# Kernel optimization log

Hardware: AMD Instinct MI355X
Metric: run time of the kernel (lower is better)

Reference implementation:

```python
"""Four-layer hybrid bidirectional encoder trunk.

Layer pattern (DEPTH=4): [A+B] -> [C] -> [A+B] -> [C], each token-mixer sub-layer
followed by a ConvFFN channel mixer.
  A: windowed grouped-query attention (|t-s|<=128) with per-head sink logit, banded blocks.
  B: LongNet-style dilated sliding-window attention, head groups (w,d) in
     {(128,1),(512,4),(2048,16)}, keys gathered by stride, group outputs merged by
     softmax-denominator weights.
  C: differential attention (two softmax maps, learned lambda, per-head RMSNorm).
All softmax heads use ALiBi (-m_h*|t-s|). Every sub-layer: sandwich RMSNorm with
adaLN shift/scale (pre) and gate (post) from the conditioning vector c.

Inputs: x (BATCH, SEQ, D_MODEL), c (BATCH, D_MODEL) + stacked per-layer parameters.
Output: (BATCH, SEQ, D_MODEL).
"""
import math
import jax
import jax.numpy as jnp
from jax import lax

D_MODEL = 2048
BATCH = 2
SEQ = 4096
DEPTH = 4

HEAD_DIM = 128
N_MIX_HEADS = D_MODEL // HEAD_DIM
A_Q_HEADS = N_MIX_HEADS // 4
A_KV_HEADS = max(1, A_Q_HEADS // 2)
A_GROUP = A_Q_HEADS // A_KV_HEADS
A_RADIUS = 128
B_PAIRS = ((128, 1), (512, 4), (2048, 16))
B_N_GROUPS = len(B_PAIRS)
B_HEADS_PER_GROUP = (N_MIX_HEADS - A_Q_HEADS) // B_N_GROUPS
B_KV_HEADS = B_HEADS_PER_GROUP
AB_IN_WIDTH = HEAD_DIM * (A_Q_HEADS + 2 * A_KV_HEADS + B_N_GROUPS * B_HEADS_PER_GROUP + 2 * B_KV_HEADS)
AB_OUT_WIDTH = HEAD_DIM * (A_Q_HEADS + B_HEADS_PER_GROUP)
C_HEADS = D_MODEL // (2 * HEAD_DIM)
C_IN_WIDTH = 3 * D_MODEL
D_FF = (D_MODEL * 43 // 16 + 127) // 128 * 128
CONV_WIDTH = 3
QBLOCK = 128
EPS = 1e-6
NEG_INF = -1e30
N_EVEN = (DEPTH + 1) // 2
N_ODD = DEPTH // 2


def rms_norm(x, g):
    xf = x.astype(jnp.float32)
    y = xf * lax.rsqrt(jnp.mean(xf * xf, axis=-1, keepdims=True) + EPS)
    return (y * g.astype(jnp.float32)).astype(x.dtype)


def alibi_slopes(n):
    return 2.0 ** (-8.0 * jnp.arange(1, n + 1, dtype=jnp.float32) / n)


def banded_attention(q, k, v, radius, slopes, step, sink=None):
    """Bidirectional band attention |i-j|<=radius in blocks of `radius` queries.
    q: (Z, L, Hk, G, Dh); k, v: (Z, L, Hk, Dh); slopes/sink: (Hk, G).
    ALiBi distance = step*|i-j|. Returns out (Z, L, Hk, G, Dh), log-denominator (Z, L, Hk, G)."""
    z, length, hk, g, dh = q.shape
    nb = -(-length // radius)
    pad = nb * radius - length
    qb = jnp.pad(q, ((0, 0), (0, pad), (0, 0), (0, 0), (0, 0))).reshape(z, nb, radius, hk, g, dh)
    kv_pad = ((0, 0), (radius, radius + pad), (0, 0), (0, 0))

    def windows(t):
        tb = jnp.pad(t, kv_pad).reshape(z, nb + 2, radius, hk, dh)
        return jnp.concatenate([tb[:, :-2], tb[:, 1:-1], tb[:, 2:]], axis=2)

    kw, vw = windows(k), windows(v)
    s = jnp.einsum('znqhgd,znkhd->znhgqk', qb, kw).astype(jnp.float32) * (dh ** -0.5)
    qpos = jnp.arange(nb * radius).reshape(nb, radius)
    kpos = jnp.arange(nb)[:, None] * radius - radius + jnp.arange(3 * radius)[None, :]
    dist = jnp.abs(kpos[:, None, :] - qpos[:, :, None])
    valid = (dist <= radius) & (kpos >= 0)[:, None, :] & (kpos < length)[:, None, :]
    bias = -(slopes.astype(jnp.float32)[None, :, :, None, None]
             * (step * dist).astype(jnp.float32)[:, None, None])
    s = jnp.where(valid[:, None, None], s + bias, NEG_INF)
    m = s.max(axis=-1)
    if sink is not None:
        sk = sink.astype(jnp.float32)[None, None, :, :, None]
        m = jnp.maximum(m, sk)
    p = jnp.exp(s - m[..., None])
    den = p.sum(axis=-1)
    if sink is not None:
        den = den + jnp.exp(sk - m)
    o = jnp.einsum('znhgqk,znkhd->znqhgd', p.astype(v.dtype), vw).astype(jnp.float32)
    den_t = jnp.transpose(den, (0, 1, 4, 2, 3))
    lse_t = jnp.transpose(m + jnp.log(den), (0, 1, 4, 2, 3))
    o = (o / den_t[..., None]).reshape(z, nb * radius, hk, g, dh)[:, :length]
    lse = lse_t.reshape(z, nb * radius, hk, g)[:, :length]
    return o.astype(q.dtype), lse


def fold_stride(t, d):
    b, s = t.shape[0], t.shape[1]
    rest = t.shape[2:]
    t = jnp.moveaxis(t.reshape((b, s // d, d) + rest), 2, 1)
    return t.reshape((b * d, s // d) + rest)


def unfold_stride(t, d, b):
    l = t.shape[1]
    rest = t.shape[2:]
    t = jnp.moveaxis(t.reshape((b, d, l) + rest), 1, 2)
    return t.reshape((b, l * d) + rest)


def local_dilated_mixer(h, w_in, w_out, sink):
    """Mixers A and B as parallel head groups of one combined projection."""
    b, s, _ = h.shape
    proj = h @ w_in
    sizes = [A_Q_HEADS * HEAD_DIM, A_KV_HEADS * HEAD_DIM, A_KV_HEADS * HEAD_DIM,
             B_N_GROUPS * B_HEADS_PER_GROUP * HEAD_DIM, B_KV_HEADS * HEAD_DIM, B_KV_HEADS * HEAD_DIM]
    idx = [sum(sizes[:i + 1]) for i in range(len(sizes) - 1)]
    qa, ka, va, qb, kb, vb = jnp.split(proj, idx, axis=-1)
    slopes = alibi_slopes(N_MIX_HEADS)

    qa = qa.reshape(b, s, A_KV_HEADS, A_GROUP, HEAD_DIM)
    ka = ka.reshape(b, s, A_KV_HEADS, HEAD_DIM)
    va = va.reshape(b, s, A_KV_HEADS, HEAD_DIM)
    oa, _ = banded_attention(qa, ka, va, A_RADIUS, slopes[:A_Q_HEADS].reshape(A_KV_HEADS, A_GROUP), 1,
                             sink=sink.reshape(A_KV_HEADS, A_GROUP))
    oa = oa.reshape(b, s, A_Q_HEADS * HEAD_DIM)

    qb = qb.reshape(b, s, B_N_GROUPS, B_HEADS_PER_GROUP, HEAD_DIM)
    kb = kb.reshape(b, s, B_KV_HEADS, HEAD_DIM)
    vb = vb.reshape(b, s, B_KV_HEADS, HEAD_DIM)
    outs, lses = [], []
    for gi, (window, dil) in enumerate(B_PAIRS):
        radius = window // (2 * dil)
        start = A_Q_HEADS + gi * B_HEADS_PER_GROUP
        sl = slopes[start:start + B_HEADS_PER_GROUP][:, None]
        o, lse = banded_attention(fold_stride(qb[:, :, gi], dil)[:, :, :, None, :],
                                  fold_stride(kb, dil), fold_stride(vb, dil), radius, sl, dil)
        outs.append(unfold_stride(o[:, :, :, 0], dil, b))
        lses.append(unfold_stride(lse[..., 0], dil, b))
    wts = jax.nn.softmax(jnp.stack(lses, axis=0), axis=0)
    ob = jnp.sum(wts[..., None] * jnp.stack(outs, axis=0).astype(jnp.float32), axis=0)
    ob = ob.astype(h.dtype).reshape(b, s, B_HEADS_PER_GROUP * HEAD_DIM)
    return jnp.concatenate([oa, ob], axis=-1) @ w_out


def diff_attention(h, w_in, w_out, lam_params, subln_g, lambda_init):
    """Mixer C: dense bidirectional differential attention, swept in query blocks."""
    b, s, _ = h.shape
    q, k, v = jnp.split(h @ w_in, 3, axis=-1)
    q = q.reshape(b, s, C_HEADS, 2, HEAD_DIM)
    k = k.reshape(b, s, C_HEADS, 2, HEAD_DIM)
    v = v.reshape(b, s, C_HEADS, 2 * HEAD_DIM)
    lp = lam_params.astype(jnp.float32)
    lam = jnp.exp(jnp.sum(lp[0] * lp[1])) - jnp.exp(jnp.sum(lp[2] * lp[3])) + lambda_init
    slopes = alibi_slopes(C_HEADS)
    nb = s // QBLOCK
    qblocks = jnp.moveaxis(q.reshape(b, nb, QBLOCK, C_HEADS, 2, HEAD_DIM), 1, 0)
    kpos = jnp.arange(s)
    scale = HEAD_DIM ** -0.5

    def block(args):
        qblk, start = args
        sc = jnp.einsum('bqhjd,bkhjd->bhjqk', qblk, k).astype(jnp.float32) * scale
        qpos = start + jnp.arange(QBLOCK)
        dist = jnp.abs(qpos[:, None] - kpos[None, :]).astype(jnp.float32)
        sc = sc - slopes[None, :, None, None, None] * dist
        a = jax.nn.softmax(sc, axis=-1)
        attn = a[:, :, 0] - lam * a[:, :, 1]
        return jnp.einsum('bhqk,bkhe->bqhe', attn.astype(v.dtype), v)

    o = lax.map(block, (qblocks, jnp.arange(nb) * QBLOCK))
    o = jnp.moveaxis(o, 0, 1).reshape(b, s, C_HEADS, 2 * HEAD_DIM)
    o = rms_norm(o, subln_g) * (1.0 - lambda_init)
    return o.reshape(b, s, D_MODEL) @ w_out


def conv_ffn(h, w_up, conv_w, conv_b, w_down):
    """Gated MLP with centred depthwise conv (width 3) on the activated branch."""
    gate, up = jnp.split(h @ w_up, 2, axis=-1)
    gp = jnp.pad(gate, ((0, 0), (1, 1), (0, 0)))
    gate = gp[:, :-2] * conv_w[0] + gp[:, 1:-1] * conv_w[1] + gp[:, 2:] * conv_w[2] + conv_b
    return (jax.nn.gelu(gate, approximate=True) * up) @ w_down


def setup_inputs(seed: int = 0) -> dict:
    key = jax.random.key(seed)
    ks = jax.random.split(key, 16)

    def nrm(k, shape, scale):
        return jax.random.normal(k, shape, jnp.float32) * scale

    return {
        "x": nrm(ks[0], (BATCH, SEQ, D_MODEL), 1.0),
        "c": nrm(ks[1], (BATCH, D_MODEL), 1.0),
        "ada_w": nrm(ks[2], (DEPTH, D_MODEL, 6 * D_MODEL), D_MODEL ** -0.5),
        "ada_b": nrm(ks[3], (DEPTH, 6 * D_MODEL), 0.02),
        "norm_g": 1.0 + nrm(ks[4], (DEPTH, 4, D_MODEL), 0.02),
        "ab_w_in": nrm(ks[5], (N_EVEN, D_MODEL, AB_IN_WIDTH), D_MODEL ** -0.5),
        "ab_w_out": nrm(ks[6], (N_EVEN, AB_OUT_WIDTH, D_MODEL), AB_OUT_WIDTH ** -0.5),
        "a_sink": nrm(ks[7], (N_EVEN, A_Q_HEADS), 0.5),
        "c_w_in": nrm(ks[8], (N_ODD, D_MODEL, C_IN_WIDTH), D_MODEL ** -0.5),
        "c_w_out": nrm(ks[9], (N_ODD, D_MODEL, D_MODEL), D_MODEL ** -0.5),
        "c_lambda": nrm(ks[10], (N_ODD, 4, HEAD_DIM), 0.1),
        "c_subln_g": 1.0 + nrm(ks[11], (N_ODD, 2 * HEAD_DIM), 0.02),
        "ffn_w_up": nrm(ks[12], (DEPTH, D_MODEL, 2 * D_FF), D_MODEL ** -0.5),
        "ffn_conv_w": nrm(ks[13], (DEPTH, CONV_WIDTH, D_FF), CONV_WIDTH ** -0.5),
        "ffn_conv_b": nrm(ks[14], (DEPTH, D_FF), 0.02),
        "ffn_w_down": nrm(ks[15], (DEPTH, D_FF, D_MODEL), D_FF ** -0.5),
    }


def reference(x, c, ada_w, ada_b, norm_g, ab_w_in, ab_w_out, a_sink, c_w_in, c_w_out,
              c_lambda, c_subln_g, ffn_w_up, ffn_conv_w, ffn_conv_b, ffn_w_down):
    cond = jax.nn.silu(c)
    for layer in range(DEPTH):
        mod = cond @ ada_w[layer] + ada_b[layer]
        sh1, sc1, g1, sh2, sc2, g2 = [m[:, None, :] for m in jnp.split(mod, 6, axis=-1)]
        h = rms_norm(x, norm_g[layer, 0]) * (1.0 + sc1) + sh1
        j = layer // 2
        if layer % 2 == 0:
            y = local_dilated_mixer(h, ab_w_in[j], ab_w_out[j], a_sink[j])
        else:
            lambda_init = 0.8 - 0.6 * math.exp(-0.3 * layer)
            y = diff_attention(h, c_w_in[j], c_w_out[j], c_lambda[j], c_subln_g[j], lambda_init)
        x = x + g1 * rms_norm(y, norm_g[layer, 1])
        h = rms_norm(x, norm_g[layer, 2]) * (1.0 + sc2) + sh2
        y = conv_ffn(h, ffn_w_up[layer], ffn_conv_w[layer], ffn_conv_b[layer], ffn_w_down[layer])
        x = x + g2 * rms_norm(y, norm_g[layer, 3])
    return x
```

## Files before the change

### kernel.hip

```cpp
#include <hip/hip_runtime.h>
#include <cstdio>
#include <cstdint>
namespace pg8 {
#define PG8_LAS __attribute__((address_space(3)))
typedef unsigned short bf16_t;
typedef short bf16x8 __attribute__((ext_vector_type(8)));
typedef float f32x4 __attribute__((ext_vector_type(4)));
typedef unsigned u32x4 __attribute__((ext_vector_type(4)));
constexpr int BM = 256, BK = 64, HALF = 128, HTB = HALF * BK * 2  , STAGE_BYTES = 8 * HTB, NXCD = 8, WGM = 8;

__host__ __device__ __forceinline__ int lds_byte(int r, int c) { const int st = (r >> 4) * 2 + (c >> 5), rr = r & 15, cc = c & 31, ob = rr * 64 + cc * 2; return st * 1024 + (ob ^ (((ob >> 9) & 1) << 5)); }
__host__ __device__ __forceinline__ void stage_rc(int b, int& R, int& C) { const int st = b / 1024, sb = b % 1024, swz = sb ^ (((sb >> 9) & 1) << 5); R = (st >> 1) * 16 + swz / 64; C = (st & 1) * 32 + (swz % 64) / 2; }
__host__ __device__ __forceinline__ int perm32(int rho) { const int n = rho >> 4, i = rho & 15; return 8 * (i >> 2) + 4 * n + (i & 3); }

struct Unit { int pm, pn; };
struct Gemm { const bf16_t* A; const bf16_t* Bt; int M, N, K; };

struct StaticOrder {
    int nM, nN, nwg, G, c;
    __host__ __device__ void init(int M, int N, int G_, int c_) { nM = M / BM; nN = N / BM; nwg = nM * nN; G = G_; c = c_; }
    __host__ __device__ bool next(int i, Unit& u) const {
        const long L = (long)i * G + c; if (L >= nwg) return false;
        int wgid = (int)L; { const int q = nwg / NXCD, r = nwg % NXCD, xcd = wgid % NXCD, off = wgid / NXCD; wgid = (xcd < r ? xcd * (q + 1) : r * (q + 1) + (xcd - r) * q) + off; }
        const int nig = WGM * nN, gid = wgid / nig, fm = gid * WGM, gsz = (nM - fm) < WGM ? (nM - fm) : WGM;
// ... 37 lines not shown
                        v0 = (f32x4){a.x, a.y, b.x, b.y}; v1 = (f32x4){c.x, c.y, d.x, d.y}; }
                    v0 = v0 * sc; v1 = v1 * sc; u32x4 w; w.x = cvt_pk_bf16(v0[0], v0[1]); w.y = cvt_pk_bf16(v0[2], v0[3]); w.z = cvt_pk_bf16(v1[0], v1[1]); w.w = cvt_pk_bf16(v1[2], v1[3]);
                    *(u32x4*)(rowp + bj * HALF) = w; } }
    }
};
struct EpiF32 {
    static constexpr bool PERM = false, AFTER_DRAIN = false;
    float* C; int ldc; const float* bias;
    __device__ __forceinline__ void operator()(const f32x4 (&acc)[2][2][4][2], const Unit& u, int wr, int wc, int fr, int fq) const {
        const int row0 = u.pm * BM + wr * 64 + fr, col0 = u.pn * BM + wc * 32 + 4 * fq;
        f32x4 bv[2][2];
#pragma unroll
        for (int bj = 0; bj < 2; ++bj)
#pragma unroll
            for (int n = 0; n < 2; ++n) bv[bj][n] = bias ? *(const f32x4*)(bias + col0 + bj * HALF + n * 16) : (f32x4){0.f, 0.f, 0.f, 0.f};
#pragma unroll
        for (int ai = 0; ai < 2; ++ai)
#pragma unroll
            for (int m = 0; m < 4; ++m) { float* rowp = C + (size_t)(row0 + ai * HALF + m * 16) * ldc + col0;
#pragma unroll
                for (int bj = 0; bj < 2; ++bj)
#pragma unroll
                    for (int n = 0; n < 2; ++n) *(f32x4*)(rowp + bj * HALF + n * 16) = acc[ai][bj][m][n] + bv[bj][n]; }
    }
};
template <class Epi, class Sched, bool ALIGN_EPI = false, bool SP2 = false>
__device__ __forceinline__ void gemm_phase(PG8_LAS unsigned char* lds, const Gemm g, const Sched& S, const Epi& E) {
    int tid_ = threadIdx.x; asm volatile("" : "+v"(tid_));
    const int tid = tid_, wid = __builtin_amdgcn_readfirstlane(tid >> 6), lane = tid & 63, wr = wid >> 2, wc = wid & 3, fr = lane & 15, fq = lane >> 4;
    const int K = g.K, nt = K / BK;
    unsigned voffA[2], voffB[2];
#pragma unroll
    for (int i = 0; i < 2; ++i) { int R, C; stage_rc(tid * 16 + i * 8192, R, C); const int Rb = Epi::PERM ? ((R & ~31) + perm32(R & 31)) : R;
        voffA[i] = (unsigned)(R * K + C) * 2u; voffB[i] = (unsigned)(Rb * K + C) * 2u; }
    const size_t kstep = (size_t)(BK * 2);
    const size_t hstep = (size_t)HALF * K * 2;
    const size_t tstep = 2 * hstep;
    const unsigned ldsw = (unsigned)wid * 1024u;
    const int aoff = lds_byte(wr * 64 + fr, fq * 8), boff = lds_byte(wc * 32 + fr, fq * 8);
#define PG8_SA(b, h) (((b) * 2 + (h)) * HTB)
#define PG8_SB(b, h) ((4 + (b) * 2 + (h)) * HTB)
#define PG8_STAGE(bufoff, gbase, voff) do { _Pragma("unroll") for (int _i = 0; _i < 2; ++_i) \
        __builtin_amdgcn_global_load_lds((const unsigned*)((const char*)(gbase) + (voff)[_i]), (PG8_LAS unsigned*)(lds + (bufoff) + ldsw + _i * 8192), 16, 0, 0); } while (0)
#define PG8_LDA(dst, b, h) do { _Pragma("unroll") for (int m = 0; m < 4; ++m) _Pragma("unroll") for (int k = 0; k < 2; ++k) dst[m][k] = *(const PG8_LAS bf16x8*)(lds + PG8_SA(b, h) + aoff + m * 2048 + k * 1024); } while (0)
#define PG8_LDB(dst, b, h) do { _Pragma("unroll") for (int n = 0; n < 2; ++n) _Pragma("unroll") for (int k = 0; k < 2; ++k) dst[n][k] = *(const PG8_LAS bf16x8*)(lds + PG8_SB(b, h) + boff + n * 2048 + k * 1024); } while (0)
#define PG8_MMA(ai, bj, At, Bt) do { __builtin_amdgcn_s_setprio(1); _Pragma("unroll") for (int m = 0; m < 4; ++m) _Pragma("unroll") for (int n = 0; n < 2; ++n) _Pragma("unroll") for (int k = 0; k < 2; ++k) \
// ... 302 lines not shown
#undef SBAR
}
constexpr int DM = 2048, BATCH = 2, SEQ = 4096, DEPTH = 4, M = BATCH * SEQ;
constexpr int AB_IN = 3584, AB_OUT = 1024, C_IN = 6144, DFF = 5504, UPW = 2 * DFF, MODW = 6 * DM;
constexpr float EPS = 1e-6f;
constexpr int NWAVES = 8;
constexpr size_t MiB = 1u << 20;
constexpr size_t WS_CTL = 0, CTL_ZERO_BYTES = 2 * MiB;
constexpr size_t WS_MOD = 2 * MiB;
constexpr size_t WS_PART = 3 * MiB;
constexpr size_t WS_NRM = 12 * MiB;
constexpr size_t WS_WABIN = 16 * MiB;
constexpr size_t WS_WABOUT = 44 * MiB;
constexpr size_t WS_WCIN = 52 * MiB;
constexpr size_t WS_WCOUT = 100 * MiB;
constexpr size_t WS_WUP = 116 * MiB;
constexpr size_t WS_WDOWN = 288 * MiB;
constexpr size_t WS_H = 376 * MiB;
constexpr size_t WS_PROJ = 408 * MiB;
constexpr size_t WS_ATT = 504 * MiB;
constexpr size_t WS_LSE = WS_ATT + 64 * MiB;
constexpr size_t WS_O = 632 * MiB;
constexpr size_t WS_Y = 664 * MiB;
constexpr size_t WS_GU = 728 * MiB;
constexpr size_t WS_ACT = 900 * MiB;
constexpr size_t WS_END = 986 * MiB;
static_assert(WS_PART + (size_t)DEPTH * 16 * BATCH * MODW * 4 <= WS_WABIN, "ws map");
static_assert(WS_WABIN + (size_t)2 * AB_IN * DM * 2 <= WS_WABOUT && WS_WABOUT + (size_t)2 * DM * AB_OUT * 2 <= WS_WCIN, "ws map");
static_assert(WS_WCIN + (size_t)2 * C_IN * DM * 2 <= WS_WCOUT && WS_WCOUT + (size_t)2 * DM * DM * 2 <= WS_WUP, "ws map");
static_assert(WS_WUP + (size_t)4 * UPW * DM * 2 <= WS_WDOWN && WS_WDOWN + (size_t)4 * DM * DFF * 2 <= WS_H, "ws map");
static_assert(WS_H + (size_t)M * DM * 2 <= WS_PROJ && WS_PROJ + (size_t)M * C_IN * 2 <= WS_ATT && WS_ATT + (size_t)2 * M * DM * 4 <= WS_O, "ws map");
static_assert(WS_ATT + (size_t)3 * M * 512 * 4 <= WS_LSE && WS_LSE + (size_t)3 * M * 4 * 4 <= WS_O, "ws map");
static_assert(WS_O + (size_t)M * DM * 2 <= WS_Y && WS_Y + (size_t)M * DM * 4 <= WS_GU && WS_GU + (size_t)M * UPW * 2 <= WS_ACT && WS_ACT + (size_t)M * DFF * 2 <= WS_END, "ws map");
constexpr int CW_BAR = 4096;
constexpr int RING_OFF = 0, RING_BYTES = 131072;
constexpr int LDSCTL_OFF = RING_BYTES, MISC_OFF = LDSCTL_OFF + 320;
constexpr int LDS_BYTES = 147456;
static_assert(att::SHM_ATTN <= RING_BYTES, "attention LDS fits the ring region");

#define GAS __attribute__((address_space(1)))
#define LAS __attribute__((address_space(3)))
typedef unsigned short bf16;
typedef unsigned v4u __attribute__((ext_vector_type(4)));
typedef unsigned v2u __attribute__((ext_vector_type(2)));
typedef float f32x4 __attribute__((ext_vector_type(4)));
typedef GAS unsigned gu32;
#define LDS_WAIT() asm volatile("s_waitcnt lgkmcnt(0)" ::: "memory")
__device__ __forceinline__ unsigned pk2(float lo, float hi) { unsigned r; asm volatile("v_cvt_pk_bf16_f32 %0, %1, %2" : "=v"(r) : "v"(lo), "v"(hi)); return r; }
__device__ __forceinline__ float bf_lo(unsigned w) { return __uint_as_float(w << 16); }
__device__ __forceinline__ float bf_hi(unsigned w) { return __uint_as_float(w & 0xffff0000u); }
#define XB_TMO      128
#define XB_XCNT(j)  (256  + 64 * (j))
#define XB_XSUB(j)  (1280 + 64 * (j))
#define XB_XGEN(j)  (2304 + 64 * (j))
#define XB_TOP      3328
#define XB_TOPGEN   3392
#define XCD_BAR_WORDS 3456
#define XB_SPIN_CAP (1u << 18)

// ... 47 lines not shown
            __builtin_amdgcn_fence(__ATOMIC_ACQUIRE, "agent");
            xb_add(&bar[XB_XGEN(b.x)], 1u);
            asm volatile("s_waitcnt vmcnt(0)" ::: "memory");
        } else {
            XB_SPIN(xb_ld(&bar[XB_XGEN(b.x)]) == gen, bar);
            __builtin_amdgcn_fence(__ATOMIC_ACQUIRE, "agent");
            asm volatile("s_waitcnt vmcnt(0)" ::: "memory");
        }
    }
    __syncthreads();
}
struct Frame {
    LAS unsigned char* lds; char* ldsg;
    int tid, lane, wave, G, gw, NGW;
    const float *x, *c, *ada_w, *ada_b, *norm_g, *ab_w_in, *ab_w_out, *a_sink, *c_w_in, *c_w_out, *c_lambda, *c_subln_g, *w_up, *conv_w, *conv_b, *w_down;
    float* out; unsigned char* ws;
};
#define PHASE_IDS() int tid = threadIdx.x; asm volatile("" : "+v"(tid)); const int lane = tid & 63, wave = __builtin_amdgcn_readfirstlane(tid >> 6), gw = (int)blockIdx.x * NWAVES + wave; (void)lane; (void)gw
__device__ __forceinline__ float wave_sum(float v) {
#pragma unroll
    for (int o = 1; o < 64; o <<= 1) v += __shfl_xor(v, o);
    return v;
}
__device__ __forceinline__ void transpose_item(const float* W, int K, int N, bf16* WT, LAS float* scr, int item, int lane) {
    const int nblk = N / 32, kb = item / nblk, nb = item % nblk, k0 = 64 * kb, n0 = 32 * nb;
#pragma unroll 8
    for (int i = 0; i < 32; ++i) { const int kk = 2 * i + (lane >> 5); scr[kk * 33 + (lane & 31)] = W[(size_t)(k0 + kk) * N + n0 + (lane & 31)]; }
    LDS_WAIT(); asm volatile("" ::: "memory");
    const int c = lane & 7;
#pragma unroll
    for (int j = 0; j < 4; ++j) { const int n = (lane >> 3) + 8 * j; const LAS float* s = scr + (8 * c) * 33 + n;
        v4u o; o.x = pk2(s[0 * 33], s[1 * 33]); o.y = pk2(s[2 * 33], s[3 * 33]); o.z = pk2(s[4 * 33], s[5 * 33]); o.w = pk2(s[6 * 33], s[7 * 33]);
        *(GAS v4u*)(WT + (size_t)(n0 + n) * K + k0 + 8 * c) = o; }
    LDS_WAIT(); asm volatile("" ::: "memory");
}
__device__ __forceinline__ float silu_f(float v) { return v / (1.f + __expf(-v)); }

__device__ __forceinline__ void p0a_prologue(Frame& F) {
    PHASE_IDS();
    LAS float* scr = (LAS float*)(F.lds + RING_OFF + wave * 16384);
    constexpr int I_ABIN = (DM / 64) * (AB_IN / 32), I_ABOUT = (AB_OUT / 64) * (DM / 32), I_CIN = (DM / 64) * (C_IN / 32), I_COUT = (DM / 64) * (DM / 32),
                  I_UP = (DM / 64) * (UPW / 32), I_DOWN = (DFF / 64) * (DM / 32);
    constexpr int NT_ITEMS = 2 * I_ABIN + 2 * I_ABOUT + 2 * I_CIN + 2 * I_COUT + 4 * I_UP + 4 * I_DOWN;
    bf16* wabin = (bf16*)(F.ws + WS_WABIN); bf16* wabout = (bf16*)(F.ws + WS_WABOUT); bf16* wcin = (bf16*)(F.ws + WS_WCIN); bf16* wcout = (bf16*)(F.ws + WS_WCOUT);
    bf16* wup = (bf16*)(F.ws + WS_WUP); bf16* wdown = (bf16*)(F.ws + WS_WDOWN);
    for (int it = gw; it < NT_ITEMS; it += F.NGW) {
        int r = it;
        if (r < 2 * I_ABIN) { const int j = r / I_ABIN; transpose_item(F.ab_w_in + (size_t)j * DM * AB_IN, DM, AB_IN, wabin + (size_t)j * AB_IN * DM, scr, r % I_ABIN, lane); continue; } r -= 2 * I_ABIN;
        if (r < 2 * I_ABOUT) { const int j = r / I_ABOUT; transpose_item(F.ab_w_out + (size_t)j * AB_OUT * DM, AB_OUT, DM, wabout + (size_t)j * DM * AB_OUT, scr, r % I_ABOUT, lane); continue; } r -= 2 * I_ABOUT;
        if (r < 2 * I_CIN) { const int j = r / I_CIN; transpose_item(F.c_w_in + (size_t)j * DM * C_IN, DM, C_IN, wcin + (size_t)j * C_IN * DM, scr, r % I_CIN, lane); continue; } r -= 2 * I_CIN;
        if (r < 2 * I_COUT) { const int j = r / I_COUT; transpose_item(F.c_w_out + (size_t)j * DM * DM, DM, DM, wcout + (size_t)j * DM * DM, scr, r % I_COUT, lane); continue; } r -= 2 * I_COUT;
        if (r < 4 * I_UP) { const int j = r / I_UP; transpose_item(F.w_up + (size_t)j * DM * UPW, DM, UPW, wup + (size_t)j * UPW * DM, scr, r % I_UP, lane); continue; } r -= 4 * I_UP;
        { const int j = r / I_DOWN; transpose_item(F.w_down + (size_t)j * DFF * DM, DFF, DM, wdown + (size_t)j * DM * DFF, scr, r % I_DOWN, lane); }
    }
    float* part = (float*)(F.ws + WS_PART);
    constexpr int NCH = MODW / 256, NKC = 16, KCH = DM / NKC;
    for (int it = gw; it < DEPTH * NCH * NKC; it += F.NGW) {
        const int kc = it % NKC, nch = (it / NKC) % NCH, l = it / (NKC * NCH), k0 = kc * KCH;
        const float c0a = silu_f(F.c[k0 + lane]), c0b = silu_f(F.c[k0 + 64 + lane]), c1a = silu_f(F.c[DM + k0 + lane]), c1b = silu_f(F.c[DM + k0 + 64 + lane]);
        const float* wp = F.ada_w + ((size_t)l * DM + k0) * MODW + nch * 256 + 4 * lane;
        f32x4 a0 = {0.f, 0.f, 0.f, 0.f}, a1 = {0.f, 0.f, 0.f, 0.f};
#pragma unroll 8
        for (int k = 0; k < 64; ++k) { const f32x4 w = *(const f32x4*)(wp + (size_t)k * MODW); const float s0 = __shfl(c0a, k), s1 = __shfl(c1a, k); a0 += w * s0; a1 += w * s1; }
#pragma unroll 8
        for (int k = 0; k < 64; ++k) { const f32x4 w = *(const f32x4*)(wp + (size_t)(64 + k) * MODW); const float s0 = __shfl(c0b, k), s1 = __shfl(c1b, k); a0 += w * s0; a1 += w * s1; }
        float* pp = part + (((size_t)l * NKC + kc) * BATCH) * MODW + nch * 256 + 4 * lane;
        *(f32x4*)pp = a0; *(f32x4*)(pp + MODW) = a1;
    }
}
__device__ __forceinline__ void p0b_modreduce(Frame& F) {
    PHASE_IDS();
    const float* part = (const float*)(F.ws + WS_PART); float* mod = (float*)(F.ws + WS_MOD);
    for (int i = blockIdx.x * (NWAVES * 64) + tid; i < DEPTH * BATCH * MODW; i += F.G * NWAVES * 64) {
        const int n = i % MODW, b = (i / MODW) % BATCH, l = i / (MODW * BATCH);
        float s = F.ada_b[l * MODW + n];
// ... 59 lines not shown
}
__device__ __forceinline__ void rows_bmerge(Frame& F, const float* OB, const float* LSE, bf16* O) {
    PHASE_IDS();
    for (int m = gw; m < M; m += F.NGW) {
        const int hb = lane >> 4;
        const float e0 = LSE[(size_t)m * 4 + hb], e1 = LSE[((size_t)M + m) * 4 + hb], e2 = LSE[((size_t)2 * M + m) * 4 + hb];
        const float mx = fmaxf(e0, fmaxf(e1, e2));
        float w0 = __expf(e0 - mx), w1 = __expf(e1 - mx), w2 = __expf(e2 - mx); const float inv = 1.f / (w0 + w1 + w2); w0 *= inv; w1 *= inv; w2 *= inv;
        const float* p = OB + (size_t)m * 512 + 8 * lane;
        const f32x4 a0 = *(const f32x4*)p, a1 = *(const f32x4*)(p + 4);
        const f32x4 b0 = *(const f32x4*)(p + (size_t)M * 512), b1 = *(const f32x4*)(p + (size_t)M * 512 + 4);
        const f32x4 c0 = *(const f32x4*)(p + (size_t)2 * M * 512), c1 = *(const f32x4*)(p + (size_t)2 * M * 512 + 4);
        const f32x4 r0 = a0 * w0 + b0 * w1 + c0 * w2, r1 = a1 * w0 + b1 * w1 + c1 * w2;
        v4u o; o.x = pk2(r0.x, r0.y); o.y = pk2(r0.z, r0.w); o.z = pk2(r1.x, r1.y); o.w = pk2(r1.z, r1.w);
        *(v4u*)(O + (size_t)m * AB_OUT + 512 + 8 * lane) = o;
    }
}
__device__ __forceinline__ float gelu_tanh(float v) {
    const float u = 0.7978845608028654f * (v + 0.044715f * v * v * v);
    const float e = __expf(2.f * u);
    const float t = 1.f - 2.f / (e + 1.f);
    return 0.5f * v * (1.f + t);
}
__device__ __forceinline__ void phase_act(Frame& F, const bf16* GU, const float* cw, const float* cb, bf16* ACT) {
    PHASE_IDS();
    constexpr int NC8 = DFF / 8, RB = 8, NRB = M / RB;
    for (int it = blockIdx.x * (NWAVES * 64) + tid; it < NRB * NC8; it += F.G * NWAVES * 64) {
        const int c8 = it % NC8, rb = it / NC8, c = c8 * 8, m0 = rb * RB;
        float w0[8], w1[8], w2[8], bb[8];
#pragma unroll
        for (int i = 0; i < 8; ++i) { w0[i] = cw[c + i]; w1[i] = cw[DFF + c + i]; w2[i] = cw[2 * DFF + c + i]; bb[i] = cb[c + i]; }
        v4u gp, gc, gn;
        if ((m0 % SEQ) == 0) gp = (v4u){0u, 0u, 0u, 0u}; else gp = *(const v4u*)(GU + (size_t)(m0 - 1) * UPW + c);
        gc = *(const v4u*)(GU + (size_t)m0 * UPW + c);
#pragma unroll
        for (int rr = 0; rr < RB; ++rr) {
            const int m = m0 + rr;
            if ((m % SEQ) == SEQ - 1) gn = (v4u){0u, 0u, 0u, 0u}; else gn = *(const v4u*)(GU + (size_t)(m + 1) * UPW + c);
            const v4u up = *(const v4u*)(GU + (size_t)m * UPW + DFF + c);
            float r[8];
#pragma unroll
            for (int q = 0; q < 4; ++q) {
                const float a_lo = w0[2 * q] * bf_lo(gp[q]) + w1[2 * q] * bf_lo(gc[q]) + w2[2 * q] * bf_lo(gn[q]) + bb[2 * q];
                const float a_hi = w0[2 * q + 1] * bf_hi(gp[q]) + w1[2 * q + 1] * bf_hi(gc[q]) + w2[2 * q + 1] * bf_hi(gn[q]) + bb[2 * q + 1];
                r[2 * q] = gelu_tanh(a_lo) * bf_lo(up[q]); r[2 * q + 1] = gelu_tanh(a_hi) * bf_hi(up[q]);
            }
            v4u o; o.x = pk2(r[0], r[1]); o.y = pk2(r[2], r[3]); o.z = pk2(r[4], r[5]); o.w = pk2(r[6], r[7]);
            *(v4u*)(ACT + (size_t)m * DFF + c) = o;
            gp = gc; gc = gn;
        }
    }
}
__device__ __forceinline__ float alibi16(int i) { return exp2f(-0.5f * (float)(i + 1)); }
__device__ __forceinline__ void phase_attn_ab(Frame& F, int jl) {
    const bf16* P = (const bf16*)(F.ws + WS_PROJ); bf16* O = (bf16*)(F.ws + WS_O); float* OB = (float*)(F.ws + WS_ATT); float* LSE = (float*)(F.ws + WS_LSE);
    for (int u = blockIdx.x; u < 512; u += F.G) {
        att::UnitArgs a;
        if (u < 128) {
            const int qb = u % 16, qh = (u / 16) % 4, b = u / 64, q0 = qb * 256; const size_t row0 = (size_t)b * SEQ;
            a.Q = (const GAS bf16*)P + (row0 + q0) * AB_IN + qh * 128; a.ldq = AB_IN;
            a.K = (const GAS bf16*)P + row0 * AB_IN + 512 + (qh >> 1) * 128; a.V = (const GAS bf16*)P + row0 * AB_IN + 768 + (qh >> 1) * 128; a.ldk = AB_IN;
            a.q0 = q0; a.L = SEQ; a.kt0 = q0 / 64 - 2; a.nt = 8;
            a.nsl = -alibi16(qh) / att::SCALE; a.radius = 128.f; a.m_init = F.a_sink[jl * 4 + qh] / att::SCALE; a.l_init = 1.f;
            a.Of = nullptr; a.Ob = (GAS bf16*)O + (row0 + q0) * AB_OUT + qh * 128; a.ldo = AB_OUT; a.lse = nullptr; a.ldl = 0;
        } else {
            const int v = (u - 128) % 128, gi = (u - 128) / 128, dil = gi == 0 ? 1 : (gi == 1 ? 4 : 16), L = SEQ / dil;
            int qb, r, hb, b;
            if (gi == 0) { qb = v % 16; r = 0; hb = (v / 16) % 4; b = v / 64; }
            else if (gi == 1) { qb = v % 4; r = (v / 4) % 4; hb = (v / 16) % 4; b = v / 64; }
            else { qb = 0; r = v % 16; hb = (v / 16) % 4; b = v / 64; }
            const int q0 = qb * 256; const size_t seq0 = (size_t)b * SEQ + r, rowq = seq0 + (size_t)dil * q0;
            a.Q = (const GAS bf16*)P + rowq * AB_IN + 1024 + gi * 512 + hb * 128; a.ldq = (long)dil * AB_IN;
            a.K = (const GAS bf16*)P + seq0 * AB_IN + 2560 + hb * 128; a.V = (const GAS bf16*)P + seq0 * AB_IN + 3072 + hb * 128; a.ldk = (long)dil * AB_IN;
// ... 61 lines not shown
#ifndef ENC_DUP
#define ENC_DUP 0
#endif
#define DUP(bit) for (int rep_ = 0; rep_ < (((ENC_DUP) & (bit)) ? 2 : 1); ++rep_)
constexpr int CW_QUEUE = 8192;
struct Args { const float* in[16]; float* out; unsigned char* ws; };
__global__ void __launch_bounds__(NWAVES * 64, 2) enc_fwd(Args args) {
    extern __shared__ __attribute__((aligned(16))) unsigned char lds[];
    Frame F;
    F.lds = (LAS unsigned char*)lds; F.ldsg = (char*)lds;
    F.tid = threadIdx.x; F.lane = F.tid & 63; F.wave = __builtin_amdgcn_readfirstlane(F.tid >> 6);
    F.G = gridDim.x; F.gw = blockIdx.x * NWAVES + F.wave; F.NGW = F.G * NWAVES;
    F.x = args.in[0]; F.c = args.in[1]; F.ada_w = args.in[2]; F.ada_b = args.in[3]; F.norm_g = args.in[4]; F.ab_w_in = args.in[5]; F.ab_w_out = args.in[6]; F.a_sink = args.in[7];
    F.c_w_in = args.in[8]; F.c_w_out = args.in[9]; F.c_lambda = args.in[10]; F.c_subln_g = args.in[11]; F.w_up = args.in[12]; F.conv_w = args.in[13]; F.conv_b = args.in[14]; F.w_down = args.in[15];
    F.out = args.out; F.ws = args.ws;
    gu32* ctl = (gu32*)(F.ws + WS_CTL);
    for (int u = F.tid; u < (LDS_BYTES - LDSCTL_OFF) / 4; u += NWAVES * 64) ((LAS unsigned*)(F.lds + LDSCTL_OFF))[u] = 0u;
    __syncthreads();
    (void)xcd_barrier_post((unsigned*)(ctl + CW_BAR), (volatile LAS unsigned*)(F.lds + MISC_OFF) + 8);
#define GB() do { unsigned char* wsb_ = args.ws; asm volatile("" : "+s"(wsb_)); XcdBarrier bar_; bar_.bar = (unsigned*)(wsb_ + WS_CTL) + CW_BAR; bar_.x = xb_xcc_id(); \
        bar_.st = (volatile LAS unsigned*)(F.lds + MISC_OFF) + 8; xcd_barrier(bar_); } while (0)
    float* mod = (float*)(F.ws + WS_MOD);
    bf16* H = (bf16*)(F.ws + WS_H); bf16* PROJ = (bf16*)(F.ws + WS_PROJ); bf16* O = (bf16*)(F.ws + WS_O); bf16* Y = (bf16*)(F.ws + WS_Y);
    bf16* GU = (bf16*)(F.ws + WS_GU); bf16* ACT = (bf16*)(F.ws + WS_ACT); float* AT = (float*)(F.ws + WS_ATT);

    DUP(1) p0a_prologue(F);
    GB();
    p0b_modreduce(F);
    GB();
    rows_pre(F, F.x, F.norm_g, mod + 1 * DM, mod + 0 * DM, H);
    GB();

    for (int s = 0; s < 8; ++s) {
        const int l = s >> 1, sub = s & 1, jl = l >> 1, even = !(l & 1);
        const float* modl = mod + (size_t)l * BATCH * MODW;
        {
            pg8::Gemm g; bf16* dst; int N;
            if (sub == 0) { if (even) { N = AB_IN; g.Bt = (const bf16*)(F.ws + WS_WABIN) + (size_t)jl * AB_IN * DM; } else { N = C_IN; g.Bt = (const bf16*)(F.ws + WS_WCIN) + (size_t)jl * C_IN * DM; } dst = PROJ; }
            else { N = UPW; g.Bt = (const bf16*)(F.ws + WS_WUP) + (size_t)l * UPW * DM; dst = GU; }
            g.A = H; g.M = M; g.N = N; g.K = DM;
            pg8::StaticOrder S; S.init(M, N, F.G, (int)blockIdx.x);
            pg8::EpiBf16<0> E{dst, N, nullptr, 0, 0, 1.f};
            DUP(4) pg8::gemm_phase<pg8::EpiBf16<0>, pg8::StaticOrder, true, true>(F.lds + RING_OFF, g, S, E);
        }
        GB();
        if (sub == 0) {
            if (even) { DUP(16) phase_attn_ab(F, jl); GB(); rows_bmerge(F, AT, (const float*)(F.ws + WS_LSE), O); }
            else { phase_cnorm(F); GB(); phase_attn_c(F, ctl + CW_QUEUE + 64 * jl); GB();
                rows_subln(F, AT, AT + (size_t)M * DM, F.c_lambda + (size_t)jl * 4 * 128, F.c_subln_g + (size_t)jl * 256, 0.8f - 0.6f * __expf(-0.3f * (float)l), O); }
        } else phase_act(F, GU, F.conv_w + (size_t)l * 3 * DFF, F.conv_b + (size_t)l * DFF, ACT);
        GB();
        {
            pg8::Gemm g; int K;
            if (sub == 0) { if (even) { K = AB_OUT; g.Bt = (const bf16*)(F.ws + WS_WABOUT) + (size_t)jl * DM * AB_OUT; } else { K = DM; g.Bt = (const bf16*)(F.ws + WS_WCOUT) + (size_t)jl * DM * DM; } g.A = O; }
            else { K = DFF; g.Bt = (const bf16*)(F.ws + WS_WDOWN) + (size_t)l * DM * DFF; g.A = ACT; }
            g.M = M; g.N = DM; g.K = K;
            pg8::StaticOrder S; S.init(M, DM, F.G, (int)blockIdx.x);
            pg8::EpiBf16<0> E{Y, DM, nullptr, 0, 0, 1.f};
            DUP(8) pg8::gemm_phase<pg8::EpiBf16<0>, pg8::StaticOrder, false, true>(F.lds + RING_OFF, g, S, E);
        }
        GB();
        {
            const float* xs = (s == 0) ? F.x : F.out;
            if (sub == 0) rows_post(F, Y, xs, F.out, modl + 2 * DM, F.norm_g + ((size_t)l * 4 + 1) * DM, F.norm_g + ((size_t)l * 4 + 2) * DM, modl + 4 * DM, modl + 3 * DM, H, true);
            else { const int ln = l + 1 < DEPTH ? l + 1 : l; const float* modn = mod + (size_t)ln * BATCH * MODW;
                rows_post(F, Y, xs, F.out, modl + 5 * DM, F.norm_g + ((size_t)l * 4 + 3) * DM, F.norm_g + ((size_t)ln * 4 + 0) * DM, modn + 1 * DM, modn + 0 * DM, H, l + 1 < DEPTH); }
        }
        if (s < 7) GB();
    }
#undef GB
}

extern "C" void kernel_launch(void* const* d_in, const int* in_sizes, int n_in, void* d_out, int out_size, void* d_ws, size_t ws_size, hipStream_t stream) {
// ... 18 lines not shown
```

Measured before the change: 4.928 ms.

## Fuse depthwise conv and GELU gating into the FFN up-projection GEMM epilogue

The up-projection weights are reordered so that each 256-column output tile holds matching 128-channel gate and up halves. The GEMM epilogue then applies the width-3 depthwise conv along the sequence, using DPP row shifts inside a wave and LDS exchange across waves. It also applies the tanh-GELU gating and writes bf16 ACT directly, removing the round trip of the full GU intermediate through global memory. Rows at the edges of each 256-row tile have neighbours outside the tile, so their raw gate and up values go to small HG/HU buffers and a separate fixup pass recomputes those rows after the barrier. The cost is a heavier epilogue with an extra workgroup barrier and more register pressure in the GEMM.

Measured after the change: 4.597 ms. -6.7%, faster.

```diff
diff --git a/kernel.hip b/kernel.hip
--- a/kernel.hip
+++ b/kernel.hip
@@ -83,6 +83,63 @@
                 for (int bj = 0; bj < 2; ++bj)
 #pragma unroll
                     for (int n = 0; n < 2; ++n) *(f32x4*)(rowp + bj * HALF + n * 16) = acc[ai][bj][m][n] + bv[bj][n]; }
+    }
+};
+
+template <int CTRL> __device__ __forceinline__ float dpp_mov(float x) { return __builtin_bit_cast(float, __builtin_amdgcn_mov_dpp(__builtin_bit_cast(int, x), CTRL, 0xf, 0xf, true)); }
+template <int CTRL> __device__ __forceinline__ float dpp_upd(float old, float x) { return __builtin_bit_cast(float, __builtin_amdgcn_update_dpp(__builtin_bit_cast(int, old), __builtin_bit_cast(int, x), CTRL, 0xf, 0xf, false)); }
+__device__ __forceinline__ float gelu_tanh_mul(float v, float up) {
+    const float e = __builtin_amdgcn_exp2f(v * fmaf(v * v, -0.10294324f, -2.3022082f));
+    return v * up * __builtin_amdgcn_rcpf(1.f + e);
+}
+struct EpiAct {
+    static constexpr bool PERM = true, AFTER_DRAIN = false;
+    bf16_t* ACT; int dff; const float* cw; const float* cb; float* HG; float* HU; PG8_LAS float* bnd;
+    __device__ __forceinline__ void operator()(const f32x4 (&acc)[2][2][4][2], const Unit& u, int wr, int wc, int fr, int fq) const {
+        const int chl = wc * 32 + 8 * fq, ch = u.pn * 128 + chl;
+        if (fr == 0) {
+#pragma unroll
+            for (int ai = 0; ai < 2; ++ai) { PG8_LAS float* p = bnd + ((2 * ai + wr) * 2 + 0) * 128 + chl; *(PG8_LAS f32x4*)p = acc[ai][0][0][0]; *(PG8_LAS f32x4*)(p + 4) = acc[ai][0][0][1]; } }
+        if (fr == 15) {
+#pragma unroll
+            for (int ai = 0; ai < 2; ++ai) { PG8_LAS float* p = bnd + ((2 * ai + wr) * 2 + 1) * 128 + chl; *(PG8_LAS f32x4*)p = acc[ai][0][3][0]; *(PG8_LAS f32x4*)(p + 4) = acc[ai][0][3][1]; } }
+        if (wr == 0 && fr <= 1) { float* p = HG + ((size_t)u.pm * 4 + fr) * dff + ch; *(f32x4*)p = acc[0][0][0][0]; *(f32x4*)(p + 4) = acc[0][0][0][1];
+            if (fr == 0) { float* q = HU + ((size_t)u.pm * 2 + 0) * dff + ch; *(f32x4*)q = acc[0][1][0][0]; *(f32x4*)(q + 4) = acc[0][1][0][1]; } }
+        if (wr == 1 && fr >= 14) { float* p = HG + ((size_t)u.pm * 4 + 2 + (fr - 14)) * dff + ch; *(f32x4*)p = acc[1][0][3][0]; *(f32x4*)(p + 4) = acc[1][0][3][1];
+            if (fr == 15) { float* q = HU + ((size_t)u.pm * 2 + 1) * dff + ch; *(f32x4*)q = acc[1][1][3][0]; *(f32x4*)(q + 4) = acc[1][1][3][1]; } }
+        f32x4 w0[2], w1[2], w2[2], bb[2];
+#pragma unroll
+        for (int n = 0; n < 2; ++n) { w0[n] = *(const f32x4*)(cw + ch + 4 * n); w1[n] = *(const f32x4*)(cw + dff + ch + 4 * n); w2[n] = *(const f32x4*)(cw + 2 * dff + ch + 4 * n); bb[n] = *(const f32x4*)(cb + ch + 4 * n); }
+        asm volatile("s_waitcnt lgkmcnt(0)" ::: "memory"); __builtin_amdgcn_s_barrier(); asm volatile("" ::: "memory");
+        f32x4 bp[2][2], bn[2][2];
+#pragma unroll
+        for (int ai = 0; ai < 2; ++ai) { const int c = 2 * ai + wr;
+#pragma unroll
+            for (int n = 0; n < 2; ++n) {
+                bp[ai][n] = c > 0 ? *(const PG8_LAS f32x4*)(bnd + ((c - 1) * 2 + 1) * 128 + chl + 4 * n) : (f32x4){0.f, 0.f, 0.f, 0.f};
+                bn[ai][n] = c < 3 ? *(const PG8_LAS f32x4*)(bnd + ((c + 1) * 2 + 0) * 128 + chl + 4 * n) : (f32x4){0.f, 0.f, 0.f, 0.f}; } }
+        const int row0 = u.pm * BM + wr * 64 + fr;
+#pragma unroll
+        for (int ai = 0; ai < 2; ++ai)
+#pragma unroll
+            for (int m = 0; m < 4; ++m) {
+                unsigned pk[4];
+#pragma unroll
+                for (int n = 0; n < 2; ++n) { float r[4];
+#pragma unroll
+                    for (int i = 0; i < 4; ++i) {
+                        const float g = acc[ai][0][m][n][i];
+                        const float oldp = (m == 0) ? bp[ai][n][i] : dpp_mov<0x121>(acc[ai][0][m == 0 ? 0 : m - 1][n][i]);
+                        const float gp = dpp_upd<0x111>(oldp, g);
+                        const float oldn = (m == 3) ? bn[ai][n][i] : dpp_mov<0x12F>(acc[ai][0][m == 3 ? 3 : m + 1][n][i]);
+                        const float gn = dpp_upd<0x101>(oldn, g);
+                        const float a = fmaf(w0[n][i], gp, fmaf(w1[n][i], g, fmaf(w2[n][i], gn, bb[n][i])));
+                        r[i] = gelu_tanh_mul(a, acc[ai][1][m][n][i]);
+                    }
+                    pk[2 * n] = cvt_pk_bf16(r[0], r[1]); pk[2 * n + 1] = cvt_pk_bf16(r[2], r[3]); }
+                u32x4 w; w.x = pk[0]; w.y = pk[1]; w.z = pk[2]; w.w = pk[3];
+                *(u32x4*)(ACT + (size_t)(row0 + ai * HALF + m * 16) * dff + ch) = w;
+            }
     }
 };
 template <class Epi, class Sched, bool ALIGN_EPI = false, bool SP2 = false>
@@ -431,7 +488,8 @@
 constexpr size_t WS_LSE = WS_ATT + 64 * MiB;
 constexpr size_t WS_O = 632 * MiB;
 constexpr size_t WS_Y = 664 * MiB;
-constexpr size_t WS_GU = 728 * MiB;
+constexpr size_t WS_HG = 728 * MiB;
+constexpr size_t WS_HU = 732 * MiB;
 constexpr size_t WS_ACT = 900 * MiB;
 constexpr size_t WS_END = 986 * MiB;
 static_assert(WS_PART + (size_t)DEPTH * 16 * BATCH * MODW * 4 <= WS_WABIN, "ws map");
@@ -440,10 +498,10 @@
 static_assert(WS_WUP + (size_t)4 * UPW * DM * 2 <= WS_WDOWN && WS_WDOWN + (size_t)4 * DM * DFF * 2 <= WS_H, "ws map");
 static_assert(WS_H + (size_t)M * DM * 2 <= WS_PROJ && WS_PROJ + (size_t)M * C_IN * 2 <= WS_ATT && WS_ATT + (size_t)2 * M * DM * 4 <= WS_O, "ws map");
 static_assert(WS_ATT + (size_t)3 * M * 512 * 4 <= WS_LSE && WS_LSE + (size_t)3 * M * 4 * 4 <= WS_O, "ws map");
-static_assert(WS_O + (size_t)M * DM * 2 <= WS_Y && WS_Y + (size_t)M * DM * 4 <= WS_GU && WS_GU + (size_t)M * UPW * 2 <= WS_ACT && WS_ACT + (size_t)M * DFF * 2 <= WS_END, "ws map");
+static_assert(WS_O + (size_t)M * DM * 2 <= WS_Y && WS_Y + (size_t)M * DM * 4 <= WS_HG && WS_HG + (size_t)(M / 256) * 4 * DFF * 4 <= WS_HU && WS_HU + (size_t)(M / 256) * 2 * DFF * 4 <= WS_ACT && WS_ACT + (size_t)M * DFF * 2 <= WS_END, "ws map");
 constexpr int CW_BAR = 4096;
 constexpr int RING_OFF = 0, RING_BYTES = 131072;
-constexpr int LDSCTL_OFF = RING_BYTES, MISC_OFF = LDSCTL_OFF + 320;
+constexpr int LDSCTL_OFF = RING_BYTES, MISC_OFF = LDSCTL_OFF + 320, BND_OFF = LDSCTL_OFF + 1024;
 constexpr int LDS_BYTES = 147456;
 static_assert(att::SHM_ATTN <= RING_BYTES, "attention LDS fits the ring region");
 
@@ -537,8 +595,9 @@
     for (int o = 1; o < 64; o <<= 1) v += __shfl_xor(v, o);
     return v;
 }
-__device__ __forceinline__ void transpose_item(const float* W, int K, int N, bf16* WT, LAS float* scr, int item, int lane) {
+__device__ __forceinline__ void transpose_item(const float* W, int K, int N, bf16* WT, LAS float* scr, int item, int lane, int remap = 0) {
     const int nblk = N / 32, kb = item / nblk, nb = item % nblk, k0 = 64 * kb, n0 = 32 * nb;
+    int d0 = n0; if (remap) { const int isup = n0 >= DFF, c0 = n0 - isup * DFF; d0 = (c0 >> 7) * 256 + isup * 128 + (c0 & 127); }
 #pragma unroll 8
     for (int i = 0; i < 32; ++i) { const int kk = 2 * i + (lane >> 5); scr[kk * 33 + (lane & 31)] = W[(size_t)(k0 + kk) * N + n0 + (lane & 31)]; }
     LDS_WAIT(); asm volatile("" ::: "memory");
@@ -546,7 +605,7 @@
 #pragma unroll
     for (int j = 0; j < 4; ++j) { const int n = (lane >> 3) + 8 * j; const LAS float* s = scr + (8 * c) * 33 + n;
         v4u o; o.x = pk2(s[0 * 33], s[1 * 33]); o.y = pk2(s[2 * 33], s[3 * 33]); o.z = pk2(s[4 * 33], s[5 * 33]); o.w = pk2(s[6 * 33], s[7 * 33]);
-        *(GAS v4u*)(WT + (size_t)(n0 + n) * K + k0 + 8 * c) = o; }
+        *(GAS v4u*)(WT + (size_t)(d0 + n) * K + k0 + 8 * c) = o; }
     LDS_WAIT(); asm volatile("" ::: "memory");
 }
 __device__ __forceinline__ float silu_f(float v) { return v / (1.f + __expf(-v)); }
@@ -565,7 +624,7 @@
         if (r < 2 * I_ABOUT) { const int j = r / I_ABOUT; transpose_item(F.ab_w_out + (size_t)j * AB_OUT * DM, AB_OUT, DM, wabout + (size_t)j * DM * AB_OUT, scr, r % I_ABOUT, lane); continue; } r -= 2 * I_ABOUT;
         if (r < 2 * I_CIN) { const int j = r / I_CIN; transpose_item(F.c_w_in + (size_t)j * DM * C_IN, DM, C_IN, wcin + (size_t)j * C_IN * DM, scr, r % I_CIN, lane); continue; } r -= 2 * I_CIN;
         if (r < 2 * I_COUT) { const int j = r / I_COUT; transpose_item(F.c_w_out + (size_t)j * DM * DM, DM, DM, wcout + (size_t)j * DM * DM, scr, r % I_COUT, lane); continue; } r -= 2 * I_COUT;
-        if (r < 4 * I_UP) { const int j = r / I_UP; transpose_item(F.w_up + (size_t)j * DM * UPW, DM, UPW, wup + (size_t)j * UPW * DM, scr, r % I_UP, lane); continue; } r -= 4 * I_UP;
+        if (r < 4 * I_UP) { const int j = r / I_UP; transpose_item(F.w_up + (size_t)j * DM * UPW, DM, UPW, wup + (size_t)j * UPW * DM, scr, r % I_UP, lane, 1); continue; } r -= 4 * I_UP;
         { const int j = r / I_DOWN; transpose_item(F.w_down + (size_t)j * DFF * DM, DFF, DM, wdown + (size_t)j * DM * DFF, scr, r % I_DOWN, lane); }
     }
     float* part = (float*)(F.ws + WS_PART);
@@ -671,33 +730,22 @@
     const float t = 1.f - 2.f / (e + 1.f);
     return 0.5f * v * (1.f + t);
 }
-__device__ __forceinline__ void phase_act(Frame& F, const bf16* GU, const float* cw, const float* cb, bf16* ACT) {
+__device__ __forceinline__ void phase_actfix(Frame& F, const float* cw, const float* cb, bf16* ACT) {
     PHASE_IDS();
-    constexpr int NC8 = DFF / 8, RB = 8, NRB = M / RB;
-    for (int it = blockIdx.x * (NWAVES * 64) + tid; it < NRB * NC8; it += F.G * NWAVES * 64) {
-        const int c8 = it % NC8, rb = it / NC8, c = c8 * 8, m0 = rb * RB;
-        float w0[8], w1[8], w2[8], bb[8];
-#pragma unroll
-        for (int i = 0; i < 8; ++i) { w0[i] = cw[c + i]; w1[i] = cw[DFF + c + i]; w2[i] = cw[2 * DFF + c + i]; bb[i] = cb[c + i]; }
-        v4u gp, gc, gn;
-        if ((m0 % SEQ) == 0) gp = (v4u){0u, 0u, 0u, 0u}; else gp = *(const v4u*)(GU + (size_t)(m0 - 1) * UPW + c);
-        gc = *(const v4u*)(GU + (size_t)m0 * UPW + c);
-#pragma unroll
-        for (int rr = 0; rr < RB; ++rr) {
-            const int m = m0 + rr;
-            if ((m % SEQ) == SEQ - 1) gn = (v4u){0u, 0u, 0u, 0u}; else gn = *(const v4u*)(GU + (size_t)(m + 1) * UPW + c);
-            const v4u up = *(const v4u*)(GU + (size_t)m * UPW + DFF + c);
-            float r[8];
-#pragma unroll
-            for (int q = 0; q < 4; ++q) {
-                const float a_lo = w0[2 * q] * bf_lo(gp[q]) + w1[2 * q] * bf_lo(gc[q]) + w2[2 * q] * bf_lo(gn[q]) + bb[2 * q];
-                const float a_hi = w0[2 * q + 1] * bf_hi(gp[q]) + w1[2 * q + 1] * bf_hi(gc[q]) + w2[2 * q + 1] * bf_hi(gn[q]) + bb[2 * q + 1];
-                r[2 * q] = gelu_tanh(a_lo) * bf_lo(up[q]); r[2 * q + 1] = gelu_tanh(a_hi) * bf_hi(up[q]);
-            }
-            v4u o; o.x = pk2(r[0], r[1]); o.y = pk2(r[2], r[3]); o.z = pk2(r[4], r[5]); o.w = pk2(r[6], r[7]);
-            *(v4u*)(ACT + (size_t)m * DFF + c) = o;
-            gp = gc; gc = gn;
-        }
+    const float* HG = (const float*)(F.ws + WS_HG); const float* HU = (const float*)(F.ws + WS_HU);
+    constexpr int NC4 = DFF / 4, NT = M / 256;
+    for (int it = (int)blockIdx.x * (NWAVES * 64) + tid; it < 2 * NT * NC4; it += F.G * NWAVES * 64) {
+        const int c = (it % NC4) * 4, rr = it / NC4, pm = rr >> 1, side = rr & 1;
+        const f32x4 z = {0.f, 0.f, 0.f, 0.f}; f32x4 gp, gc, gn, up; size_t row;
+        if (side == 0) { gp = (pm % (SEQ / 256) == 0) ? z : *(const f32x4*)(HG + ((size_t)(pm - 1) * 4 + 3) * DFF + c); gc = *(const f32x4*)(HG + ((size_t)pm * 4 + 0) * DFF + c);
+            gn = *(const f32x4*)(HG + ((size_t)pm * 4 + 1) * DFF + c); up = *(const f32x4*)(HU + ((size_t)pm * 2 + 0) * DFF + c); row = (size_t)pm * 256; }
+        else { gp = *(const f32x4*)(HG + ((size_t)pm * 4 + 2) * DFF + c); gc = *(const f32x4*)(HG + ((size_t)pm * 4 + 3) * DFF + c);
+            gn = (pm % (SEQ / 256) == SEQ / 256 - 1) ? z : *(const f32x4*)(HG + ((size_t)(pm + 1) * 4 + 0) * DFF + c); up = *(const f32x4*)(HU + ((size_t)pm * 2 + 1) * DFF + c); row = (size_t)pm * 256 + 255; }
+        const f32x4 w0 = *(const f32x4*)(cw + c), w1 = *(const f32x4*)(cw + DFF + c), w2 = *(const f32x4*)(cw + 2 * DFF + c), bb = *(const f32x4*)(cb + c);
+        float r[4];
+#pragma unroll
+        for (int i = 0; i < 4; ++i) r[i] = pg8::gelu_tanh_mul(fmaf(w0[i], gp[i], fmaf(w1[i], gc[i], fmaf(w2[i], gn[i], bb[i]))), up[i]);
+        v2u o; o.x = pk2(r[0], r[1]); o.y = pk2(r[2], r[3]); *(v2u*)(ACT + row * DFF + c) = o;
     }
 }
 __device__ __forceinline__ float alibi16(int i) { return exp2f(-0.5f * (float)(i + 1)); }
@@ -805,7 +853,7 @@
         bar_.st = (volatile LAS unsigned*)(F.lds + MISC_OFF) + 8; xcd_barrier(bar_); } while (0)
     float* mod = (float*)(F.ws + WS_MOD);
     bf16* H = (bf16*)(F.ws + WS_H); bf16* PROJ = (bf16*)(F.ws + WS_PROJ); bf16* O = (bf16*)(F.ws + WS_O); bf16* Y = (bf16*)(F.ws + WS_Y);
-    bf16* GU = (bf16*)(F.ws + WS_GU); bf16* ACT = (bf16*)(F.ws + WS_ACT); float* AT = (float*)(F.ws + WS_ATT);
+    bf16* ACT = (bf16*)(F.ws + WS_ACT); float* AT = (float*)(F.ws + WS_ATT);
 
     DUP(1) p0a_prologue(F);
     GB();
@@ -817,21 +865,25 @@
     for (int s = 0; s < 8; ++s) {
         const int l = s >> 1, sub = s & 1, jl = l >> 1, even = !(l & 1);
         const float* modl = mod + (size_t)l * BATCH * MODW;
-        {
-            pg8::Gemm g; bf16* dst; int N;
-            if (sub == 0) { if (even) { N = AB_IN; g.Bt = (const bf16*)(F.ws + WS_WABIN) + (size_t)jl * AB_IN * DM; } else { N = C_IN; g.Bt = (const bf16*)(F.ws + WS_WCIN) + (size_t)jl * C_IN * DM; } dst = PROJ; }
-            else { N = UPW; g.Bt = (const bf16*)(F.ws + WS_WUP) + (size_t)l * UPW * DM; dst = GU; }
+        if (sub == 0) {
+            pg8::Gemm g; int N;
+            if (even) { N = AB_IN; g.Bt = (const bf16*)(F.ws + WS_WABIN) + (size_t)jl * AB_IN * DM; } else { N = C_IN; g.Bt = (const bf16*)(F.ws + WS_WCIN) + (size_t)jl * C_IN * DM; }
             g.A = H; g.M = M; g.N = N; g.K = DM;
             pg8::StaticOrder S; S.init(M, N, F.G, (int)blockIdx.x);
-            pg8::EpiBf16<0> E{dst, N, nullptr, 0, 0, 1.f};
+            pg8::EpiBf16<0> E{PROJ, N, nullptr, 0, 0, 1.f};
             DUP(4) pg8::gemm_phase<pg8::EpiBf16<0>, pg8::StaticOrder, true, true>(F.lds + RING_OFF, g, S, E);
+        } else {
+            pg8::Gemm g; g.A = H; g.Bt = (const bf16*)(F.ws + WS_WUP) + (size_t)l * UPW * DM; g.M = M; g.N = UPW; g.K = DM;
+            pg8::StaticOrder S; S.init(M, UPW, F.G, (int)blockIdx.x);
+            pg8::EpiAct E{ACT, DFF, F.conv_w + (size_t)l * 3 * DFF, F.conv_b + (size_t)l * DFF, (float*)(F.ws + WS_HG), (float*)(F.ws + WS_HU), (LAS float*)(F.lds + BND_OFF)};
+            DUP(4) pg8::gemm_phase<pg8::EpiAct, pg8::StaticOrder, true, true>(F.lds + RING_OFF, g, S, E);
         }
         GB();
         if (sub == 0) {
             if (even) { DUP(16) phase_attn_ab(F, jl); GB(); rows_bmerge(F, AT, (const float*)(F.ws + WS_LSE), O); }
             else { phase_cnorm(F); GB(); phase_attn_c(F, ctl + CW_QUEUE + 64 * jl); GB();
                 rows_subln(F, AT, AT + (size_t)M * DM, F.c_lambda + (size_t)jl * 4 * 128, F.c_subln_g + (size_t)jl * 256, 0.8f - 0.6f * __expf(-0.3f * (float)l), O); }
-        } else phase_act(F, GU, F.conv_w + (size_t)l * 3 * DFF, F.conv_b + (size_t)l * DFF, ACT);
+        } else phase_actfix(F, F.conv_w + (size_t)l * 3 * DFF, F.conv_b + (size_t)l * DFF, ACT);
         GB();
         {
             pg8::Gemm g; int K;
```
